# Kernel optimization log

Measured on AMD Instinct MI355X. Metric: run time of the kernel, lower is better.

## Reference

```python
import jax, jax.numpy as jnp
from jax import lax

D_MODEL = 1024
BATCH = 4
SEQ = 4096
DEPTH = 2
DEC_BATCH = 128
DEC_SEQ = 1
PAST_LEN = 8192

N_MIXERS = 2
HEAD_DIM = 64
RWKV_HEADS = D_MODEL // HEAD_DIM
DECAY_LORA = 64
AAA_LORA = 64
GATE_LORA = 128
N_MIX_VEC = 6
ATT_HEADS = D_MODEL // HEAD_DIM
KV_HEADS = 4
GROUP = ATT_HEADS // KV_HEADS
WINDOW = 128
ATT_BLOCK = 128
ROPE_DIM = HEAD_DIM // 4
ROPE_THETA = 500000.0
D_FF = 4 * D_MODEL
N_RWKV = (DEPTH + N_MIXERS - 1) // N_MIXERS
N_ATTN = DEPTH // N_MIXERS
NORM_EPS = 1e-6
LNX_EPS = 64e-5
N_ADA = 6


def rms_norm(x, g):
    xf = x.astype(jnp.float32)
    y = xf * lax.rsqrt(jnp.mean(xf * xf, axis=-1, keepdims=True) + NORM_EPS)
    return (y * g.astype(jnp.float32)).astype(x.dtype)


def ada_params(c, w, b):
    m = jax.nn.silu(c) @ w + b
    m = m.reshape(c.shape[0], N_ADA, 1, D_MODEL)
    return [m[:, i] for i in range(N_ADA)]


def pre_norm(x, g, shift, scale):
    return rms_norm(x, g) * (1 + scale) + shift


def rope_partial(x, pos):
    half = ROPE_DIM // 2
    inv_freq = ROPE_THETA ** (-jnp.arange(half, dtype=jnp.float32) / half)
    ang = pos.astype(jnp.float32)[:, None] * inv_freq[None, :]
    cos = jnp.cos(ang)[:, None, :]
    sin = jnp.sin(ang)[:, None, :]
    xf = x[..., :ROPE_DIM].astype(jnp.float32)
    x1, x2 = xf[..., :half], xf[..., half:]
    rot = jnp.concatenate([x1 * cos - x2 * sin, x2 * cos + x1 * sin], axis=-1).astype(x.dtype)
    return jnp.concatenate([rot, x[..., ROPE_DIM:]], axis=-1)


def sink_softmax(scores, sink):
    s = sink[:, :, None, None]
    m = jnp.maximum(jnp.max(scores, axis=-1, keepdims=True), s)
    p = jnp.exp(scores - m)
    return p / (jnp.sum(p, axis=-1, keepdims=True) + jnp.exp(s - m))


def sq_relu_mlp(h, w_up, w_down):
    return jnp.square(jax.nn.relu(h @ w_up)) @ w_down


def wkv7_step(state, inp):
    r_t, w_t, k_t, v_t, a_t, b_t = inp
    sa = jnp.einsum('bhij,bhj->bhi', state, a_t)
    state = (state * w_t[:, :, None, :] + sa[..., None] * b_t[:, :, None, :]
             + v_t[..., None] * k_t[:, :, None, :])
    y = jnp.einsum('bhij,bhj->bhi', state, r_t)
    return state, y


def rwkv7_time_mix(h, shift_prev, wkv_prev, mix, w_r, w_k, w_v, w_o, w0, w1, w2,
                   a0, a1, a2, g1, g2, k_k, k_a, r_k, lnx_g, lnx_b):
    B, S, D = h.shape
    H, N = RWKV_HEADS, HEAD_DIM
    f32 = jnp.float32
    prev = jnp.concatenate([shift_prev[:, None, :].astype(h.dtype), h[:, :-1]], axis=1)
    xx = prev - h
    xr, xw, xk, xv, xa, xg = [h + xx * mix[i] for i in range(N_MIX_VEC)]
    r = xr @ w_r
    k = xk @ w_k
    v = xv @ w_v
    w = -jax.nn.softplus(-(w0 + jnp.tanh(xw @ w1) @ w2)) - 0.5
    a = jax.nn.sigmoid(a0 + (xa @ a1) @ a2)
    g = jax.nn.sigmoid(xg @ g1) @ g2
    heads = lambda t: t.reshape(B, S, H, N).astype(f32)
    kk = heads(k * k_k)
    kk = kk / jnp.maximum(jnp.sqrt(jnp.sum(kk * kk, axis=-1, keepdims=True)), 1e-12)
    k = k * (1 + (a - 1) * k_a)
    r_h, k_h, v_h, a_h = heads(r), heads(k), heads(v), heads(a)
    decay = jnp.exp(-jnp.exp(heads(w)))
    seq_first = lambda t: jnp.moveaxis(t, 1, 0)
    xs = tuple(seq_first(t) for t in (r_h, decay, k_h, v_h, -kk, kk * a_h))
    state, y = lax.scan(wkv7_step, wkv_prev.astype(f32), xs)
    y = jnp.moveaxis(y, 0, 1)
    mu = jnp.mean(y, axis=-1, keepdims=True)
    var = jnp.mean(jnp.square(y - mu), axis=-1, keepdims=True)
    y = ((y - mu) * lax.rsqrt(var + LNX_EPS) * lnx_g.astype(f32).reshape(H, N)
         + lnx_b.astype(f32).reshape(H, N))
    bonus = jnp.sum(r_h * k_h * r_k.astype(f32), axis=-1, keepdims=True) * v_h
    out = ((y + bonus).reshape(B, S, D).astype(h.dtype) * g) @ w_o
    return out, h[:, -1], state.astype(wkv_prev.dtype)


def qkv_proj(h, w_qkv, b_qkv, pos):
    B, S, _ = h.shape
    qkv = h @ w_qkv + b_qkv
    nq, nk = ATT_HEADS * HEAD_DIM, KV_HEADS * HEAD_DIM
    q = qkv[..., :nq].reshape(B, S, ATT_HEADS, HEAD_DIM)
    k = qkv[..., nq:nq + nk].reshape(B, S, KV_HEADS, HEAD_DIM)
    v = qkv[..., nq + nk:].reshape(B, S, KV_HEADS, HEAD_DIM)
    return rope_partial(q, pos), rope_partial(k, pos), v


def swa_prompt(h, w_qkv, b_qkv, w_o, sink):
    B, S, _ = h.shape
    pos = jnp.arange(S, dtype=jnp.int32)
    q, k, v = qkv_proj(h, w_qkv, b_qkv, pos)
    nb = S // ATT_BLOCK
    qb = q.reshape(B, nb, ATT_BLOCK, KV_HEADS, GROUP, HEAD_DIM)
    kb = k.reshape(B, nb, ATT_BLOCK, KV_HEADS, HEAD_DIM)
    vb = v.reshape(B, nb, ATT_BLOCK, KV_HEADS, HEAD_DIM)

    def with_prev(t):
        prev = jnp.concatenate([jnp.zeros_like(t[:, :1]), t[:, :-1]], axis=1)
        return jnp.concatenate([prev, t], axis=2)

    kw, vw = with_prev(kb), with_prev(vb)
    scores = jnp.einsum('bnqkgd,bnskd->bnkgqs', qb, kw,
                        preferred_element_type=jnp.float32) * (HEAD_DIM ** -0.5)
    blk = jnp.arange(nb, dtype=jnp.int32)[:, None, None]
    qpos = blk * ATT_BLOCK + jnp.arange(ATT_BLOCK, dtype=jnp.int32)[None, :, None]
    kpos = (blk - 1) * ATT_BLOCK + jnp.arange(2 * ATT_BLOCK, dtype=jnp.int32)[None, None, :]
    mask = (kpos <= qpos) & (kpos >= qpos - WINDOW) & (kpos >= 0)
    scores = jnp.where(mask[None, :, None, None], scores, -jnp.inf)
    probs = sink_softmax(scores, sink.astype(jnp.float32).reshape(KV_HEADS, GROUP)).astype(h.dtype)
    o = jnp.einsum('bnkgqs,bnskd->bnqkgd', probs, vw).reshape(B, S, ATT_HEADS * HEAD_DIM)
    w_keep = min(WINDOW, S)
    return o @ w_o, k[:, S - w_keep:], v[:, S - w_keep:]


def swa_sample(h, k_buf, v_buf, w_qkv, b_qkv, w_o, sink):
    B, S, _ = h.shape
    W = k_buf.shape[1]
    qpos = PAST_LEN + jnp.arange(S, dtype=jnp.int32)
    q, k, v = qkv_proj(h, w_qkv, b_qkv, qpos)
    k_all = jnp.concatenate([k_buf.astype(k.dtype), k], axis=1)
    v_all = jnp.concatenate([v_buf.astype(v.dtype), v], axis=1)
    kpos = jnp.concatenate([PAST_LEN - W + jnp.arange(W, dtype=jnp.int32), qpos])
    mask = (kpos[None, :] <= qpos[:, None]) & (kpos[None, :] >= qpos[:, None] - WINDOW)
    qg = q.reshape(B, S, KV_HEADS, GROUP, HEAD_DIM)
    scores = jnp.einsum('bqkgd,bskd->bkgqs', qg, k_all,
                        preferred_element_type=jnp.float32) * (HEAD_DIM ** -0.5)
    scores = jnp.where(mask, scores, -jnp.inf)
    probs = sink_softmax(scores, sink.astype(jnp.float32).reshape(KV_HEADS, GROUP)).astype(h.dtype)
    o = jnp.einsum('bkgqs,bskd->bqkgd', probs, v_all).reshape(B, S, ATT_HEADS * HEAD_DIM)
    return o @ w_o, k_all[:, S:], v_all[:, S:]


def setup_inputs(seed: int = 0) -> dict:
    key = jax.random.key(seed)
    ks = iter(jax.random.split(key, 64))
    f32 = jnp.float32

    def nrm(shape, scale):
        return jax.random.normal(next(ks), shape, f32) * scale

    def uni(shape, lo, hi):
        return jax.random.uniform(next(ks), shape, f32, lo, hi)

    D, H, N = D_MODEL, RWKV_HEADS, HEAD_DIM
    w_buf = min(WINDOW, PAST_LEN)
    qkv_out = (ATT_HEADS + 2 * KV_HEADS) * HEAD_DIM
    return {
        'x_prompt': nrm((BATCH, SEQ, D), 1.0),
        'x_sample': nrm((DEC_BATCH, DEC_SEQ, D), 1.0),
        'c_prompt': nrm((BATCH, D), 1.0),
        'c_sample': nrm((DEC_BATCH, D), 1.0),
        'state_wkv': nrm((N_RWKV, DEC_BATCH, H, N, N), 0.3),
        'state_shift': nrm((N_RWKV, DEC_BATCH, D), 1.0),
        'cache_k': nrm((N_ATTN, DEC_BATCH, w_buf, KV_HEADS, HEAD_DIM), 1.0),
        'cache_v': nrm((N_ATTN, DEC_BATCH, w_buf, KV_HEADS, HEAD_DIM), 1.0),
        'norm1_g': 1.0 + nrm((DEPTH, D), 0.05),
        'norm2_g': 1.0 + nrm((DEPTH, D), 0.05),
        'ada_w': nrm((DEPTH, D, N_ADA * D), 0.5 * D ** -0.5),
        'ada_b': nrm((DEPTH, N_ADA * D), 0.02),
        'mlp_up': nrm((DEPTH, D, D_FF), D ** -0.5),
        'mlp_down': nrm((DEPTH, D_FF, D), D_FF ** -0.5),
        'final_g': 1.0 + nrm((D,), 0.05),
        'rw_mix': uni((N_RWKV, N_MIX_VEC, D), 0.0, 1.0),
        'rw_wr': nrm((N_RWKV, D, D), D ** -0.5),
        'rw_wk': nrm((N_RWKV, D, D), D ** -0.5),
        'rw_wv': nrm((N_RWKV, D, D), D ** -0.5),
        'rw_wo': nrm((N_RWKV, D, D), D ** -0.5),
        'rw_w0': uni((N_RWKV, D), -6.0, 1.0),
        'rw_w1': nrm((N_RWKV, D, DECAY_LORA), D ** -0.5),
        'rw_w2': nrm((N_RWKV, DECAY_LORA, D), 0.5 * DECAY_LORA ** -0.5),
        'rw_a0': nrm((N_RWKV, D), 0.5),
        'rw_a1': nrm((N_RWKV, D, AAA_LORA), D ** -0.5),
        'rw_a2': nrm((N_RWKV, AAA_LORA, D), 0.5 * AAA_LORA ** -0.5),
        'rw_g1': nrm((N_RWKV, D, GATE_LORA), D ** -0.5),
        'rw_g2': nrm((N_RWKV, GATE_LORA, D), GATE_LORA ** -0.5),
        'rw_kk': 0.85 + nrm((N_RWKV, D), 0.05),
        'rw_ka': 1.0 + nrm((N_RWKV, D), 0.05),
        'rw_rk': nrm((N_RWKV, H, N), 0.1),
        'rw_lnx_g': 1.0 + nrm((N_RWKV, D), 0.05),
        'rw_lnx_b': nrm((N_RWKV, D), 0.02),
        'at_wqkv': nrm((N_ATTN, D, qkv_out), D ** -0.5),
        'at_bqkv': nrm((N_ATTN, qkv_out), 0.02),
        'at_wo': nrm((N_ATTN, ATT_HEADS * HEAD_DIM, D), (ATT_HEADS * HEAD_DIM) ** -0.5),
        'at_sink': nrm((N_ATTN, ATT_HEADS), 1.0),
    }


def reference(x_prompt, x_sample, c_prompt, c_sample, state_wkv, state_shift, cache_k, cache_v,
              norm1_g, norm2_g, ada_w, ada_b, mlp_up, mlp_down, final_g,
              rw_mix, rw_wr, rw_wk, rw_wv, rw_wo, rw_w0, rw_w1, rw_w2, rw_a0, rw_a1, rw_a2,
              rw_g1, rw_g2, rw_kk, rw_ka, rw_rk, rw_lnx_g, rw_lnx_b,
              at_wqkv, at_bqkv, at_wo, at_sink):
    xp, xs = x_prompt, x_sample
    bp = xp.shape[0]
    wkv_p, wkv_s, sh_p, sh_s = [], [], [], []
    k_p, k_s, v_p, v_s = [], [], [], []
    for i in range(DEPTH):
        mp = ada_params(c_prompt, ada_w[i], ada_b[i])
        ms = ada_params(c_sample, ada_w[i], ada_b[i])
        hp = pre_norm(xp, norm1_g[i], mp[0], mp[1])
        hs = pre_norm(xs, norm1_g[i], ms[0], ms[1])
        j = i // N_MIXERS
        if i % N_MIXERS == 0:
            prm = (rw_mix[j], rw_wr[j], rw_wk[j], rw_wv[j], rw_wo[j], rw_w0[j], rw_w1[j], rw_w2[j],
                   rw_a0[j], rw_a1[j], rw_a2[j], rw_g1[j], rw_g2[j], rw_kk[j], rw_ka[j], rw_rk[j],
                   rw_lnx_g[j], rw_lnx_b[j])
            zero_shift = jnp.zeros((bp, D_MODEL), hp.dtype)
            zero_wkv = jnp.zeros((bp, RWKV_HEADS, HEAD_DIM, HEAD_DIM), hp.dtype)
            op, shift_new_p, wkv_new_p = rwkv7_time_mix(hp, zero_shift, zero_wkv, *prm)
            os_, shift_new_s, wkv_new_s = rwkv7_time_mix(hs, state_shift[j], state_wkv[j], *prm)
            sh_p.append(shift_new_p)
# ... rest of the reference not shown
```

## Files before the change

kernel.hip:

```cpp
#include <hip/hip_runtime.h>
#include <hip/hip_cooperative_groups.h>
#include <cstdio>
namespace cg = cooperative_groups;

typedef unsigned short u16;
typedef __attribute__((ext_vector_type(8))) short bf16x8;
typedef __attribute__((ext_vector_type(4))) float f32x4;

constexpr int NP = 16384, MROWS = 16512, MPAD = 16640;
constexpr int NTHR = 512;
constexpr size_t MEG = 1048576;
constexpr int LDH = 1088, LDU = 4160;

constexpr size_t O_Y = 0, O_WKVP = 16908288, O_WKVS = 17170432, O_SHP = 25559040, O_SHS = 25563136,
                 O_KP = 25694208, O_KS = 25825280, O_VP = 30019584, O_VS = 30150656;

constexpr size_t WT_WR = 0, WT_WK = WT_WR + 1024 * LDH, WT_WV = WT_WK + 1024 * LDH, WT_WO = WT_WV + 1024 * LDH,
                 WT_W1 = WT_WO + 1024 * LDH, WT_A1 = WT_W1 + 64 * LDH, WT_G1 = WT_A1 + 64 * LDH, WT_W2 = WT_G1 + 128 * LDH,
                 WT_A2 = WT_W2 + 65536, WT_G2 = WT_A2 + 65536, WT_UP0 = WT_G2 + 131072, WT_DN0 = WT_UP0 + 4096 * LDH,
                 WT_QKV = WT_DN0 + 1024 * LDU, WT_WO1 = WT_QKV + 1536 * LDH, WT_UP1 = WT_WO1 + 1024 * LDH,
                 WT_DN1 = WT_UP1 + 4096 * LDH, WT_END = WT_DN1 + 1024 * LDU;
constexpr size_t WS_WT = 0;
constexpr size_t WS_H = WS_WT + WT_END * 2;
constexpr size_t WS_ZR = WS_H + (size_t)MPAD * LDH * 2;
// ... 473 lines not shown
  const u16* siluc = (const u16*)(p.ws + S_SILUC);
  const u16* adawt = (const u16*)(p.ws + S_ADAWT);
  float* mod = (float*)(p.ws + WS_MOD);
  for (int t = blockIdx.x; t < 96; t += gridDim.x) {
    const int layer = t / 48, nt = t % 48;
    const int m0 = 0, n0 = nt * 128;
    const float* bias = p.ada_b + layer * 6144;
    float* mo = mod + (size_t)layer * 132 * 6144;
    gemm_tile<false>(siluc, 1024, nullptr, adawt + (size_t)layer * 6144 * LDH, LDH, 6144, 1024, m0, n0, lds, [&](EPI_ARGS) {
      EPI_FOREACH(acc, if (row < 132) {
        const float4 b4 = *(const float4*)(bias + col0);
        *(float4*)(mo + (size_t)row * 6144 + col0) = make_float4(v[0] + b4.x, v[1] + b4.y, v[2] + b4.z, v[3] + b4.w);
      })
    });
  }
}

__device__ __forceinline__ void phase_norm(const Params& p, int layer, int which, bool from_input, bool shift_out) {
  const int lane = threadIdx.x & 63, w = threadIdx.x >> 6;
  const float* mod = (const float*)(p.ws + WS_MOD);
  u16* H = (u16*)(p.ws + WS_H);
  const float* g = (which ? p.norm2_g : p.norm1_g) + layer * 1024;
  const int nw = gridDim.x * 8;
  auto xrow = [&](int row) {
    return from_input ? (row < NP ? p.x_prompt + (size_t)row * 1024 : p.x_sample + (size_t)(row - NP) * 1024)
                      : (const float*)p.out + (size_t)row * 1024;
  };
  float4 gg[4];
#pragma unroll
  for (int i = 0; i < 4; ++i) gg[i] = *(const float4*)(g + lane * 4 + 256 * i);
  int row = blockIdx.x * 8 + w;
  float4 xn[4];
  if (row < MROWS) {
    const float* xr = xrow(row);
#pragma unroll
    for (int i = 0; i < 4; ++i) xn[i] = *(const float4*)(xr + lane * 4 + 256 * i);
  }
  while (row < MROWS) {
    float4 x[4];
#pragma unroll
    for (int i = 0; i < 4; ++i) x[i] = xn[i];
    const int nrow = row + nw;
    if (nrow < MROWS) {
      const float* xr = xrow(nrow);
#pragma unroll
      for (int i = 0; i < 4; ++i) xn[i] = *(const float4*)(xr + lane * 4 + 256 * i);
    }
    const int bi = bidx_of(row);
    const float* mb = mod + ((size_t)layer * 132 + bi) * 6144;
    const float* sh = mb + (which ? 3 : 0) * 1024;
    const float* sc = mb + (which ? 4 : 1) * 1024;
    float4 s4[4], c4[4];
#pragma unroll
    for (int i = 0; i < 4; ++i) {
      s4[i] = *(const float4*)(sh + lane * 4 + 256 * i);
      c4[i] = *(const float4*)(sc + lane * 4 + 256 * i);
    }
    float ss = 0.f;
#pragma unroll
    for (int i = 0; i < 4; ++i) ss += x[i].x * x[i].x + x[i].y * x[i].y + x[i].z * x[i].z + x[i].w * x[i].w;
    ss = wavesum(ss);
    const float rs = rsqrtf(ss * (1.f / 1024.f) + 1e-6f);
    const bool so = shift_out && (row >= NP || (row & 4095) == 4095);
    float* sop = row >= NP ? p.out + O_SHS + (size_t)(row - NP) * 1024 : p.out + O_SHP + (size_t)(row >> 12) * 1024;
#pragma unroll
    for (int i = 0; i < 4; ++i) {
      const int c = lane * 4 + 256 * i;
      float4 h;
      h.x = x[i].x * rs * gg[i].x * (1.f + c4[i].x) + s4[i].x;
      h.y = x[i].y * rs * gg[i].y * (1.f + c4[i].y) + s4[i].y;
      h.z = x[i].z * rs * gg[i].z * (1.f + c4[i].z) + s4[i].z;
      h.w = x[i].w * rs * gg[i].w * (1.f + c4[i].w) + s4[i].w;
      uint2 pk;
      pk.x = pack2(h.x, h.y);
      pk.y = pack2(h.z, h.w);
      *(uint2*)(H + (size_t)row * LDH + c) = pk;
      if (so) *(float4*)(sop + c) = h;
      if (from_input && row >= NP) *(float4*)(p.out + (size_t)row * 1024 + c) = x[i];
    }
    row = nrow;
  }
}

__device__ __forceinline__ void phase_final(const Params& p) {
  const int lane = threadIdx.x & 63, w = threadIdx.x >> 6;
  const int nw = gridDim.x * 8;
  for (int row = blockIdx.x * 8 + w; row < MROWS; row += nw) {
    float* xr = p.out + (size_t)row * 1024;
    float4 x[4];
    float ss = 0.f;
#pragma unroll
    for (int i = 0; i < 4; ++i) {
      x[i] = *(const float4*)(xr + lane * 4 + 256 * i);
      ss += x[i].x * x[i].x + x[i].y * x[i].y + x[i].z * x[i].z + x[i].w * x[i].w;
    }
    ss = wavesum(ss);
    const float rs = rsqrtf(ss * (1.f / 1024.f) + 1e-6f);
#pragma unroll
    for (int i = 0; i < 4; ++i) {
      const int c = lane * 4 + 256 * i;
      float4 gg = *(const float4*)(p.final_g + c);
      float4 h;
      h.x = x[i].x * rs * gg.x;
      h.y = x[i].y * rs * gg.y;
      h.z = x[i].z * rs * gg.z;
      h.w = x[i].w * rs * gg.w;
      *(float4*)(xr + c) = h;
    }
  }
}

__device__ __forceinline__ void phase_rwkv_proj(const Params& p, char* lds) {
  const u16* H = (const u16*)(p.ws + WS_H);
  const u16* wt = (const u16*)(p.ws + WS_WT);
  u16* R = (u16*)(p.ws + S_R);
  u16* Kk = (u16*)(p.ws + S_K);
  u16* V = (u16*)(p.ws + S_V);
  u16* WH = (u16*)(p.ws + S_WH);
  u16* AH = (u16*)(p.ws + S_AH);
  u16* GH = (u16*)(p.ws + S_GH);
  for (int t = blockIdx.x; t < 65 * 27; t += gridDim.x) {
    const int mt = t / 27, j = t % 27;
    const int m0 = mt * 256;
    int kind, n0, N, mixi;
    const u16* Bt;
    if (j < 8) { kind = 0; n0 = j * 128; N = 1024; mixi = 0; Bt = wt + WT_WR; }
    else if (j < 16) { kind = 1; n0 = (j - 8) * 128; N = 1024; mixi = 2; Bt = wt + WT_WK; }
    else if (j < 24) { kind = 2; n0 = (j - 16) * 128; N = 1024; mixi = 3; Bt = wt + WT_WV; }
    else if (j == 24) { kind = 3; n0 = 0; N = 64; mixi = 1; Bt = wt + WT_W1; }
    else if (j == 25) { kind = 4; n0 = 0; N = 64; mixi = 4; Bt = wt + WT_A1; }
    else { kind = 5; n0 = 0; N = 128; mixi = 5; Bt = wt + WT_G1; }
    gemm_tile<true>(H, LDH, p.rw_mix + mixi * 1024, Bt, LDH, N, 1024, m0, n0, lds, [&](EPI_ARGS) {
      u16* dst = kind == 0 ? R : kind == 1 ? Kk : kind == 2 ? V : kind == 3 ? WH : kind == 4 ? AH : GH;
      const int ld = kind < 3 ? 1024 : (kind == 5 ? 128 : 64);
      EPI_FOREACH(acc, if (row < MROWS && col0 < ld) {
        f32x4 o = v;
        if (kind == 3) {
          _Pragma("unroll") for (int q = 0; q < 4; ++q) o[q] = 1.f - 2.f / (__expf(2.f * v[q]) + 1.f);
        } else if (kind == 5) {
          _Pragma("unroll") for (int q = 0; q < 4; ++q) o[q] = sigmoidf_(v[q]);
        }
        *(uint2*)(dst + (size_t)row * ld + col0) = pack4(o);
      })
    });
  }
}

__device__ __forceinline__ void phase_rwkv_lora2(const Params& p, char* lds) {
  const u16* wt = (const u16*)(p.ws + WS_WT);
  const u16* WH = (const u16*)(p.ws + S_WH);
  const u16* AH = (const u16*)(p.ws + S_AH);
  u16* EW = (u16*)(p.ws + S_EW);
  u16* Aa = (u16*)(p.ws + S_A);
  for (int t = blockIdx.x; t < 65 * 16; t += gridDim.x) {
    const int mt = t >> 4, j = t & 15;
    const int m0 = mt * 256, n0 = (j & 7) * 128;
    const bool isw = j < 8;
    gemm_tile<false>(isw ? WH : AH, 64, nullptr, wt + (isw ? WT_W2 : WT_A2), 64, 1024, 64, m0, n0, lds, [&](EPI_ARGS) {
      const float* b0 = isw ? p.rw_w0 : p.rw_a0;
      EPI_FOREACH(acc, if (row < MROWS) {
        const float4 b4 = *(const float4*)(b0 + col0);
        const float s0 = sigmoidf_(v[0] + b4.x), s1 = sigmoidf_(v[1] + b4.y), s2 = sigmoidf_(v[2] + b4.z), s3 = sigmoidf_(v[3] + b4.w);
        if (isw) {
          const float c = 0.6065306597126334f;
          uint2 o;
          o.x = (unsigned)f2h(c * s0) | ((unsigned)f2h(c * s1) << 16);
          o.y = (unsigned)f2h(c * s2) | ((unsigned)f2h(c * s3) << 16);
          *(uint2*)(EW + (size_t)row * 1024 + col0) = o;
        } else {
          uint2 o;
          o.x = pack2(s0, s1);
          o.y = pack2(s2, s3);
          *(uint2*)(Aa + (size_t)row * 1024 + col0) = o;
        }
      })
    });
  }
}

constexpr int RING_TS = 344;
constexpr int RING_BUF = 16 * RING_TS;

__device__ __forceinline__ void phase_scan(const Params& p, char* lds) {
  const int tid = threadIdx.x, lane = tid & 63, w = tid >> 6;
  const u16* R = (const u16*)(p.ws + S_R);
  const u16* Kk = (const u16*)(p.ws + S_K);
  const u16* V = (const u16*)(p.ws + S_V);
  const u16* EW = (const u16*)(p.ws + S_EW);
  const u16* Aa = (const u16*)(p.ws + S_A);
  u16* Y = (u16*)(p.ws + WS_H);
  float* RK = (float*)(p.ws + WS_RK);
  float* ring = (float*)lds;
  float* ybuf = (float*)(lds + 2 * RING_BUF * 4);
  for (int item = blockIdx.x; item < 256; item += gridDim.x) {
    const int chain = item >> 2, qr = item & 3, b = chain >> 4, h = chain & 15;
    const size_t rowbase = (size_t)b * 4096;
    __syncthreads();
    if (tid >= 256) {
      const int pt = tid - 256, tok = pt >> 4, cq = pt & 15;
      const int ch = h * 64 + cq * 4;
      const float4 kk4 = *(const float4*)(p.rw_kk + ch), ka4 = *(const float4*)(p.rw_ka + ch), rk4 = *(const float4*)(p.rw_rk + ch);
      struct PS {
        uint2 rr, rk_, rv, ra_, re;
      };
      PS S0, S1;
      auto pload = [&](PS& S, int c) {
        const size_t off = (rowbase + (size_t)c * 16 + tok) * 1024 + ch;
        S.rr = *(const uint2*)(R + off);
        S.rk_ = *(const uint2*)(Kk + off);
        S.rv = *(const uint2*)(V + off);
        S.ra_ = *(const uint2*)(Aa + off);
        S.re = *(const uint2*)(EW + off);
      };
      auto pproc = [&](PS& S, int c) {
        const uint2 rr = S.rr, rk_ = S.rk_, rv = S.rv, ra_ = S.ra_, re = S.re;
        float rf[4] = {bflo(rr.x), bfhi(rr.x), bflo(rr.y), bfhi(rr.y)};
        float kf[4] = {bflo(rk_.x), bfhi(rk_.x), bflo(rk_.y), bfhi(rk_.y)};
        float vf[4] = {bflo(rv.x), bfhi(rv.x), bflo(rv.y), bfhi(rv.y)};
        float af[4] = {bflo(ra_.x), bfhi(ra_.x), bflo(ra_.y), bfhi(ra_.y)};
        float ef[4] = {h2f((u16)(re.x & 0xffff)), h2f((u16)(re.x >> 16)), h2f((u16)(re.y & 0xffff)), h2f((u16)(re.y >> 16))};
        const float kkw[4] = {kk4.x, kk4.y, kk4.z, kk4.w}, kaw[4] = {ka4.x, ka4.y, ka4.z, ka4.w}, rkw[4] = {rk4.x, rk4.y, rk4.z, rk4.w};
        float kkr[4], kp[4], ss = 0.f, rks = 0.f;
#pragma unroll
        for (int j = 0; j < 4; ++j) {
          kkr[j] = kf[j] * kkw[j];
          ss += kkr[j] * kkr[j];
          kp[j] = kf[j] * (1.f + (af[j] - 1.f) * kaw[j]);
          rks += rf[j] * kp[j] * rkw[j];
        }
        ss = rowsum16(ss);
        rks = rowsum16(rks);
        const float inv = 1.f / fmaxf(sqrtf(ss), 1e-12f);
        float* slot = ring + (c & 1) * RING_BUF + tok * RING_TS;
        float am[4], dc[4], bm[4], wr[4], br = 0.f, kr = 0.f;
#pragma unroll
        for (int j = 0; j < 4; ++j) {
          am[j] = -kkr[j] * inv;
          dc[j] = __expf(-ef[j]);
          bm[j] = kkr[j] * inv * af[j];
          wr[j] = dc[j] * rf[j];
          br += bm[j] * rf[j];
          kr += kp[j] * rf[j];
        }
        br = rowsum16(br);
        kr = rowsum16(kr);
        *(float4*)(slot + cq * 4) = make_float4(am[0], am[1], am[2], am[3]);
        *(float4*)(slot + 64 + cq * 4) = make_float4(dc[0], dc[1], dc[2], dc[3]);
        *(float4*)(slot + 128 + cq * 4) = make_float4(bm[0], bm[1], bm[2], bm[3]);
        *(float4*)(slot + 192 + cq * 4) = make_float4(kp[0], kp[1], kp[2], kp[3]);
        *(float4*)(slot + 256 + cq * 4) = make_float4(wr[0], wr[1], wr[2], wr[3]);
        if (cq == 0) *(float2*)(slot + 336) = make_float2(br, kr);
        if ((cq >> 2) == qr) *(float4*)(slot + 320 + (cq & 3) * 4) = make_float4(vf[0], vf[1], vf[2], vf[3]);
        if (cq == 0 && qr == 0) RK[(rowbase + (size_t)c * 16 + tok) * 16 + h] = rks;
      };
      pload(S0, 0);
      pproc(S0, 0);
      pload(S1, 1);
      pload(S0, 2);
      BAR_SYNC();
#pragma unroll 1
      for (int c = 0; c < 256; c += 2) {
        pproc(S1, c + 1);
        if (c + 3 < 256) pload(S1, c + 3);
        BAR_SYNC();
        if (c + 2 < 256) pproc(S0, c + 2);
        if (c + 4 < 256) pload(S0, c + 4);
        BAR_SYNC();
      }
    } else {
      const int rl = tid >> 4, cgp = tid & 15;
      float s0 = 0.f, s1 = 0.f, s2 = 0.f, s3 = 0.f;
      BAR_SYNC();
      for (int c = 0; c < 256; ++c) {
        if (c > 0) {
          const float yv = ybuf[((c - 1) & 1) * 256 + tid];
          Y[(rowbase + (size_t)(c - 1) * 16 + rl) * LDH + h * 64 + qr * 16 + cgp] = f2bf(yv);
        }
        const float* bufp = ring + (c & 1) * RING_BUF;
        float* yb = ybuf + (c & 1) * 256;
        struct SV {
          float4 a, w, b, k, wr;
          float v;
          float2 bk;
        };
        auto ldstep = [&](const float* slot) {
          SV r;
          r.a = *(const float4*)(slot + cgp * 4);
          r.w = *(const float4*)(slot + 64 + cgp * 4);
          r.b = *(const float4*)(slot + 128 + cgp * 4);
          r.k = *(const float4*)(slot + 192 + cgp * 4);
          r.wr = *(const float4*)(slot + 256 + cgp * 4);
          r.v = slot[320 + rl];
          r.bk = *(const float2*)(slot + 336);
          return r;
        };
        SV cur = ldstep(bufp);
#pragma unroll
        for (int tk = 0; tk < 16; ++tk) {
          SV nxt = cur;
          if (tk + 1 < 16) nxt = ldstep(bufp + (tk + 1) * RING_TS);
          float sa = s0 * cur.a.x + s1 * cur.a.y + s2 * cur.a.z + s3 * cur.a.w;
          float yw = s0 * cur.wr.x + s1 * cur.wr.y + s2 * cur.wr.z + s3 * cur.wr.w;
          const float t0 = s0 * cur.w.x + cur.v * cur.k.x;
          const float t1 = s1 * cur.w.y + cur.v * cur.k.y;
          const float t2 = s2 * cur.w.z + cur.v * cur.k.z;
          const float t3 = s3 * cur.w.w + cur.v * cur.k.w;
          sa = rowsum16(sa);
          yw = rowsum16(yw);
          s0 = t0 + sa * cur.b.x;
          s1 = t1 + sa * cur.b.y;
          s2 = t2 + sa * cur.b.z;
          s3 = t3 + sa * cur.b.w;
          const float y = yw + sa * cur.bk.x + cur.v * cur.bk.y;
          if (cgp == 0) yb[tk * 16 + rl] = y;
          cur = nxt;
        }
        BAR_SYNC();
      }
      {
        const float yv = ybuf[(255 & 1) * 256 + tid];
        Y[(rowbase + (size_t)255 * 16 + rl) * LDH + h * 64 + qr * 16 + cgp] = f2bf(yv);
      }
      float* wo = p.out + O_WKVP + (((size_t)(b * 16 + h) * 64) + qr * 16 + rl) * 64 + cgp * 4;
      *(float4*)wo = make_float4(s0, s1, s2, s3);
    }
  }
  float* sl = (float*)lds;
  for (int chain = blockIdx.x; chain < 2048; chain += gridDim.x) {
    const int b = chain >> 4, h = chain & 15;
    const size_t row = (size_t)NP + b;
    __syncthreads();
    if (w == 0) {
      const int ch = h * 64 + lane;
      const size_t off = row * 1024 + ch;
      const float rf = bf2f(R[off]), kf = bf2f(Kk[off]), vf = bf2f(V[off]), af = bf2f(Aa[off]), ef = h2f(EW[off]);
      const float kkr = kf * p.rw_kk[ch];
      const float ss = wavesum(kkr * kkr);
      const float inv = 1.f / fmaxf(sqrtf(ss), 1e-12f);
      const float kp = kf * (1.f + (af - 1.f) * p.rw_ka[ch]);
      const float rks = wavesum(rf * kp * p.rw_rk[ch]);
      sl[lane] = -kkr * inv;
      sl[64 + lane] = __expf(-ef);
      sl[128 + lane] = kkr * inv * af;
      sl[192 + lane] = kp;
      sl[256 + lane] = rf;
      sl[320 + lane] = vf;
      if (lane == 0) RK[row * 16 + h] = rks;
    }
    __syncthreads();
    const int i = tid >> 3, c8 = tid & 7;
    const float* sp = p.state_wkv + (((size_t)(b * 16 + h) * 64) + i) * 64 + c8 * 8;
    float4 sA = *(const float4*)sp, sB = *(const float4*)(sp + 4);
    float s[8] = {sA.x, sA.y, sA.z, sA.w, sB.x, sB.y, sB.z, sB.w};
    float sa = 0.f;
#pragma unroll
    for (int j = 0; j < 8; ++j) sa += s[j] * sl[c8 * 8 + j];
    sa += __shfl_xor(sa, 1);
    sa += __shfl_xor(sa, 2);
    sa += __shfl_xor(sa, 4);
    const float vv = sl[320 + i];
    float y = 0.f;
#pragma unroll
    for (int j = 0; j < 8; ++j) {
      const int cj = c8 * 8 + j;
      s[j] = s[j] * sl[64 + cj] + sa * sl[128 + cj] + vv * sl[192 + cj];
      y += s[j] * sl[256 + cj];
    }
    y += __shfl_xor(y, 1);
    y += __shfl_xor(y, 2);
    y += __shfl_xor(y, 4);
    float* wo = p.out + O_WKVS + (((size_t)(b * 16 + h) * 64) + i) * 64 + c8 * 8;
    *(float4*)wo = make_float4(s[0], s[1], s[2], s[3]);
    *(float4*)(wo + 4) = make_float4(s[4], s[5], s[6], s[7]);
    if (c8 == 0) Y[row * LDH + h * 64 + i] = f2bf(y);
  }
}

__device__ __forceinline__ void phase_gate(const Params& p, char* lds) {
  const u16* wt = (const u16*)(p.ws + WS_WT);
  const u16* GH = (const u16*)(p.ws + S_GH);
  const u16* V = (const u16*)(p.ws + S_V);
  const float* RK = (const float*)(p.ws + WS_RK);
  u16* Y = (u16*)(p.ws + WS_H);
  for (int t = blockIdx.x; t < 65 * 8; t += gridDim.x) {
    const int mt = t >> 3, nt = t & 7;
    const int m0 = mt * 256, n0 = nt * 128;
    gemm_tile<false>(GH, 128, nullptr, wt + WT_G2, 128, 1024, 128, m0, n0, lds, [&](EPI_ARGS) {
      const int hh = (n0 + wn * 64) >> 6;
#pragma unroll
      for (int mi = 0; mi < 8; ++mi) {
        const int row = m0 + wm * 128 + mi * 16 + lr;
        const int rowc = row < MROWS ? row : MROWS - 1;
        float yv[4][4];
        float sum = 0.f;
#pragma unroll
        for (int ni = 0; ni < 4; ++ni) {
          const uint2 yy = *(const uint2*)(Y + (size_t)rowc * LDH + hh * 64 + ni * 16 + lg * 4);
          yv[ni][0] = bflo(yy.x); yv[ni][1] = bfhi(yy.x); yv[ni][2] = bflo(yy.y); yv[ni][3] = bfhi(yy.y);
          sum += yv[ni][0] + yv[ni][1] + yv[ni][2] + yv[ni][3];
        }
        sum += __shfl_xor(sum, 16);
        sum += __shfl_xor(sum, 32);
        const float mu = sum * (1.f / 64.f);
        float vs = 0.f;
#pragma unroll
        for (int ni = 0; ni < 4; ++ni)
#pragma unroll
          for (int q = 0; q < 4; ++q) {
            const float d = yv[ni][q] - mu;
            vs += d * d;
          }
        vs += __shfl_xor(vs, 16);
        vs += __shfl_xor(vs, 32);
        const float rstd = rsqrtf(vs * (1.f / 64.f) + 64e-5f);
        const float rk = RK[(size_t)rowc * 16 + hh];
#pragma unroll
        for (int ni = 0; ni < 4; ++ni) {
          const int col0 = hh * 64 + ni * 16 + lg * 4;
          const uint2 vv = *(const uint2*)(V + (size_t)rowc * 1024 + col0);
          const float vf[4] = {bflo(vv.x), bfhi(vv.x), bflo(vv.y), bfhi(vv.y)};
          const float4 g4 = *(const float4*)(p.rw_lnx_g + col0), b4 = *(const float4*)(p.rw_lnx_b + col0);
          const float gg[4] = {g4.x, g4.y, g4.z, g4.w}, bb[4] = {b4.x, b4.y, b4.z, b4.w};
          f32x4 o;
#pragma unroll
          for (int q = 0; q < 4; ++q) o[q] = ((yv[ni][q] - mu) * rstd * gg[q] + bb[q] + rk * vf[q]) * acc[mi][ni][q];
          if (row < MROWS) *(uint2*)(Y + (size_t)row * LDH + col0) = pack4(o);
        }
        __builtin_amdgcn_sched_barrier(0);
      }
    });
  }
}

__device__ __forceinline__ void phase_oproj(const Params& p, char* lds, const u16* A, int K, const u16* Bt, int layer, int gidx, bool first) {
  const int ldab = K == 1024 ? LDH : LDU;
  const float* mod = (const float*)(p.ws + WS_MOD);
  for (int u = blockIdx.x; u < 320; u += gridDim.x) {
    const bool split = u >= 256;
    const int s = u - 256;
    const int m0 = split ? NP : (u >> 2) * 256, n0 = (split ? (s & 3) : (u & 3)) * 256;
    const int klen = split ? (K >> 4) : K, kbeg = split ? (s >> 2) * klen : 0;
    gemm_tile256(A + kbeg, ldab, Bt + kbeg, ldab, klen, m0, n0, lds, split, [&](EPI_ARGS) {
      EPI_FOREACH(acc, if (row < MROWS) {
        const float4 gt = *(const float4*)(mod + ((size_t)layer * 132 + bidx_of(row)) * 6144 + gidx * 1024 + col0);
        float* xp = p.out + (size_t)row * 1024 + col0;
        if (split) {
          unsafeAtomicAdd(xp + 0, gt.x * v[0]);
          unsafeAtomicAdd(xp + 1, gt.y * v[1]);
          unsafeAtomicAdd(xp + 2, gt.z * v[2]);
          unsafeAtomicAdd(xp + 3, gt.w * v[3]);
        } else {
          const float* xi = first ? p.x_prompt + (size_t)row * 1024 + col0 : xp;
          const float4 xo = *(const float4*)xi;
          *(float4*)xp = make_float4(xo.x + gt.x * v[0], xo.y + gt.y * v[1], xo.z + gt.z * v[2], xo.w + gt.w * v[3]);
        }
      })
    });
  }
}

__device__ __forceinline__ void phase_up(const Params& p, char* lds, const u16* Bt) {
  const u16* H = (const u16*)(p.ws + WS_H);
  u16* UP = (u16*)(p.ws + S_UP);
  for (int t = blockIdx.x; t < 65 * 16; t += gridDim.x) {
    const int mt = t >> 4, nt = t & 15;
    const int m0 = mt * 256, n0 = nt * 256;
    gemm_tile256(H, LDH, Bt, LDH, 1024, m0, n0, lds, mt == 64, [&](EPI_ARGS) {
      EPI_FOREACH(acc, if (row < MROWS) {
        f32x4 o;
        _Pragma("unroll") for (int q = 0; q < 4; ++q) {
          const float rl = fmaxf(v[q], 0.f);
          o[q] = rl * rl;
        }
        *(uint2*)(UP + (size_t)row * LDU + col0) = pack4(o);
      })
    });
  }
}

__device__ __forceinline__ void phase_qkv(const Params& p, char* lds) {
  const u16* H = (const u16*)(p.ws + WS_H);
  const u16* wt = (const u16*)(p.ws + WS_WT);
  const float* tab = (const float*)(p.ws + WS_TAB);
  u16* Qb = (u16*)(p.ws + S_Q);
  u16* Kb = (u16*)(p.ws + S_KB);
  u16* Vt = (u16*)(p.ws + S_VT);
  for (int t = blockIdx.x; t < 65 * 12; t += gridDim.x) {
    const int mt = t / 12, nt = t % 12;
    const int m0 = mt * 256, n0 = nt * 128;
    gemm_tile<false>(H, LDH, nullptr, wt + WT_QKV, LDH, 1536, 1024, m0, n0, lds, [&](EPI_ARGS) {
      const int hc0 = n0 + wn * 64;
#pragma unroll
      for (int mi = 0; mi < 8; ++mi) {
        const int row = m0 + wm * 128 + mi * 16 + lr;
        const bool valid = row < MROWS;
        const bool isp = row < NP;
        const int pos = row & 4095;
        const int bq = isp ? (row >> 12) : (row - NP);
        const int posidx = isp ? pos : 4096;
#pragma unroll
        for (int ni = 0; ni < 4; ++ni) {
          const int col0 = hc0 + ni * 16 + lg * 4;
          const float4 b4 = *(const float4*)(p.at_bqkv + col0);
          f32x4 v = acc[mi][ni];
          v[0] += b4.x; v[1] += b4.y; v[2] += b4.z; v[3] += b4.w;
          if (ni == 0 && hc0 < 1280) {
            const float* tp = tab + (size_t)posidx * 16 + (lg & 1) * 8;
            const float4 t0 = *(const float4*)tp, t1 = *(const float4*)(tp + 4);
            const float cs[4] = {t0.x, t0.z, t1.x, t1.z}, sn[4] = {t0.y, t0.w, t1.y, t1.w};
#pragma unroll
            for (int q = 0; q < 4; ++q) {
              const float pv = __shfl_xor(v[q], 32);
              v[q] = (lg < 2) ? (v[q] * cs[q] - pv * sn[q]) : (v[q] * cs[q] + pv * sn[q]);
            }
          }
          if (valid) {
            if (hc0 < 1024) {
              *(uint2*)(Qb + (size_t)row * 1024 + col0) = pack4(v);
            } else if (hc0 < 1280) {
              const int c2 = col0 - 1024;
              *(uint2*)(Kb + (size_t)row * 256 + c2) = pack4(v);
              if (isp) {
                if (pos >= 3968) *(float4*)(p.out + O_KP + ((size_t)(bq * 128 + pos - 3968)) * 256 + c2) = make_float4(v[0], v[1], v[2], v[3]);
              } else {
                *(float4*)(p.out + O_KS + ((size_t)(bq * 128 + 127)) * 256 + c2) = make_float4(v[0], v[1], v[2], v[3]);
              }
            } else {
              const int c3 = col0 - 1280;
              if (isp) {
                u16* vp = Vt + ((size_t)(bq * 4 + (c3 >> 6)) * 64 + (c3 & 63)) * 4096 + pos;
#pragma unroll
                for (int q = 0; q < 4; ++q) vp[(size_t)q * 4096] = f2bf(v[q]);
                if (pos >= 3968) *(float4*)(p.out + O_VP + ((size_t)(bq * 128 + pos - 3968)) * 256 + c3) = make_float4(v[0], v[1], v[2], v[3]);
              } else {
                *(float4*)(p.out + O_VS + ((size_t)(bq * 128 + 127)) * 256 + c3) = make_float4(v[0], v[1], v[2], v[3]);
              }
            }
          }
        }
        __builtin_amdgcn_sched_barrier(0);
      }
    });
  }
}

constexpr int AT_KS = 0, AT_VS = 36864, AT_PS = 36864 + 35840, AT_PW = 5376;

__device__ __forceinline__ void phase_attn(const Params& p, char* lds) {
  const int tid = threadIdx.x, lane = tid & 63, w = tid >> 6, lr = lane & 15, lg = lane >> 4;
  const u16* Qb = (const u16*)(p.ws + S_Q);
  const u16* Kb = (const u16*)(p.ws + S_KB);
  const u16* Vt = (const u16*)(p.ws + S_VT);
  u16* O = (u16*)(p.ws + S_O);
  char* Ks = lds + AT_KS;
  char* Vs = lds + AT_VS;
  char* Ps = lds + AT_PS + w * AT_PW;
  for (int u = blockIdx.x; u < 512; u += gridDim.x) {
    const int b = u >> 7, n = (u >> 2) & 31, kvh = u & 3;
    bf16x8 qfa[4][2];
    {
      const int g_ = w >> 1, hf_ = w & 1, qh_ = kvh * 4 + g_;
#pragma unroll
      for (int i = 0; i < 4; ++i) {
        const size_t tok = (size_t)b * 4096 + n * 128 + hf_ * 64 + i * 16 + lr;
        qfa[i][0] = *(const bf16x8*)(Qb + tok * 1024 + qh_ * 64 + lg * 8);
        qfa[i][1] = *(const bf16x8*)(Qb + tok * 1024 + qh_ * 64 + 32 + lg * 8);
      }
    }
    __syncthreads();
#pragma unroll
    for (int i = 0; i < 4; ++i) {
      const int c = tid + 512 * i;
      {
        const int key = c >> 3, kc = c & 7;
        const int pos = n * 128 - 128 + key;
        uint4 v = {0u, 0u, 0u, 0u};
        if (pos >= 0) v = *(const uint4*)(Kb + ((size_t)b * 4096 + pos) * 256 + kvh * 64 + kc * 8);
        *(uint4*)(Ks + key * 144 + kc * 16) = v;
      }
      {
        const int d = c >> 5, kc = c & 31;
        const int pos0 = n * 128 - 128 + kc * 8;
        uint4 v = {0u, 0u, 0u, 0u};
        if (pos0 >= 0) v = *(const uint4*)(Vt + ((size_t)(b * 4 + kvh) * 64 + d) * 4096 + pos0);
        *(uint4*)(Vs + d * 560 + kc * 16) = v;
      }
    }
    if (tid < 192) {
      const int d = tid / 3, c = tid % 3;
      *(uint4*)(Vs + d * 560 + 512 + c * 16) = uint4{0u, 0u, 0u, 0u};
    }
    {
      const int prow = lane >> 2, pc = 144 + (lane & 3) * 4;
      *(uint2*)(Ps + prow * 336 + pc * 2) = uint2{0u, 0u};
    }
    __syncthreads();
    const int g = w >> 1, hf = w & 1;
    const int qh = kvh * 4 + g;
    const float sink = p.at_sink[qh];
#pragma unroll
    for (int i = 0; i < 4; ++i) {
      const int q0 = hf * 64 + i * 16;
      const bf16x8 qf0 = qfa[i][0];
      const bf16x8 qf1 = qfa[i][1];
      f32x4 s[9];
#pragma unroll
      for (int j = 0; j < 9; ++j) {
        const char* kp = Ks + (q0 + j * 16 + lr) * 144 + lg * 16;
        const bf16x8 k0 = *(const bf16x8*)kp;
        const bf16x8 k1 = *(const bf16x8*)(kp + 64);
        f32x4 z = {0.f, 0.f, 0.f, 0.f};
        z = __builtin_amdgcn_mfma_f32_16x16x32_bf16(qf0, k0, z, 0, 0, 0);
        z = __builtin_amdgcn_mfma_f32_16x16x32_bf16(qf1, k1, z, 0, 0, 0);
        s[j] = z;
      }
      float mx[4], sum[4];
#pragma unroll
      for (int r = 0; r < 4; ++r) {
        const int ql = lg * 4 + r;
        float m = sink;
#pragma unroll
        for (int j = 0; j < 9; ++j) {
          float v = s[j][r] * 0.125f;
          bool ok = true;
          if (j == 0) ok = (lr >= ql);
          if (j == 8) ok = (lr <= ql);
          if (n == 0 && (q0 + j * 16 + lr) < 128) ok = false;
          v = ok ? v : -INFINITY;
          s[j][r] = v;
          m = fmaxf(m, v);
        }
        mx[r] = rowmax16(m);
      }
#pragma unroll
      for (int r = 0; r < 4; ++r) {
        float sm = 0.f;
#pragma unroll
        for (int j = 0; j < 9; ++j) {
          const float e = __expf(s[j][r] - mx[r]);
          s[j][r] = e;
          sm += e;
        }
        sm = rowsum16(sm);
// ... 175 lines not shown
```

Measured before the change: 2.316 ms.

## Process RWKV scan two tokens per step and widen gate/QKV/LoRA GEMM tiles

Producer threads in the prompt WKV scan now precompute combined coefficients for pairs of tokens (products of decays, cross terms and dot products). The serial consumer loop then advances the state two tokens per iteration with fewer dependent row reductions. Each pair writes per-lane partial outputs, which are summed when Y is written. Separately, the LoRA2, gate and QKV GEMMs switch to 256-wide N tiles through gemm_tile256 with a last-tile flag. This halves tile count but may reduce parallelism, and it raises LDS and register use.

```diff
diff --git a/kernel.hip b/kernel.hip
--- a/kernel.hip
+++ b/kernel.hip
@@ -649,11 +649,11 @@
   const u16* AH = (const u16*)(p.ws + S_AH);
   u16* EW = (u16*)(p.ws + S_EW);
   u16* Aa = (u16*)(p.ws + S_A);
-  for (int t = blockIdx.x; t < 65 * 16; t += gridDim.x) {
-    const int mt = t >> 4, j = t & 15;
-    const int m0 = mt * 256, n0 = (j & 7) * 128;
-    const bool isw = j < 8;
-    gemm_tile<false>(isw ? WH : AH, 64, nullptr, wt + (isw ? WT_W2 : WT_A2), 64, 1024, 64, m0, n0, lds, [&](EPI_ARGS) {
+  for (int t = blockIdx.x; t < 65 * 8; t += gridDim.x) {
+    const int mt = t >> 3, j = t & 7;
+    const int m0 = mt * 256, n0 = (j & 3) * 256;
+    const bool isw = j < 4;
+    gemm_tile256(isw ? WH : AH, 64, wt + (isw ? WT_W2 : WT_A2), 64, 64, m0, n0, lds, mt == 64, [&](EPI_ARGS) {
       const float* b0 = isw ? p.rw_w0 : p.rw_a0;
       EPI_FOREACH(acc, if (row < MROWS) {
         const float4 b4 = *(const float4*)(b0 + col0);
@@ -675,8 +675,8 @@
   }
 }
 
-constexpr int RING_TS = 344;
-constexpr int RING_BUF = 16 * RING_TS;
+constexpr int PAIR_TS = 624;
+constexpr int PAIR_BUF = 8 * PAIR_TS;
 
 __device__ __forceinline__ void phase_scan(const Params& p, char* lds) {
   const int tid = threadIdx.x, lane = tid & 63, w = tid >> 6;
@@ -688,80 +688,139 @@
   u16* Y = (u16*)(p.ws + WS_H);
   float* RK = (float*)(p.ws + WS_RK);
   float* ring = (float*)lds;
-  float* ybuf = (float*)(lds + 2 * RING_BUF * 4);
+  float* ybuf = (float*)(lds + 2 * PAIR_BUF * 4);
   for (int item = blockIdx.x; item < 256; item += gridDim.x) {
     const int chain = item >> 2, qr = item & 3, b = chain >> 4, h = chain & 15;
     const size_t rowbase = (size_t)b * 4096;
     __syncthreads();
     if (tid >= 256) {
-      const int pt = tid - 256, tok = pt >> 4, cq = pt & 15;
+      const int pt = tid - 256, grp = pt >> 7, pair = (pt & 127) >> 4, cq = pt & 15;
       const int ch = h * 64 + cq * 4;
       const float4 kk4 = *(const float4*)(p.rw_kk + ch), ka4 = *(const float4*)(p.rw_ka + ch), rk4 = *(const float4*)(p.rw_rk + ch);
       struct PS {
-        uint2 rr, rk_, rv, ra_, re;
+        uint2 rr[2], rk_[2], rv[2], ra_[2], re[2];
       };
       PS S0, S1;
-      auto pload = [&](PS& S, int c) {
-        const size_t off = (rowbase + (size_t)c * 16 + tok) * 1024 + ch;
-        S.rr = *(const uint2*)(R + off);
-        S.rk_ = *(const uint2*)(Kk + off);
-        S.rv = *(const uint2*)(V + off);
-        S.ra_ = *(const uint2*)(Aa + off);
-        S.re = *(const uint2*)(EW + off);
+      auto pload = [&](PS& S, int c) __attribute__((always_inline)) {
+#pragma unroll
+        for (int q = 0; q < 2; ++q) {
+          const size_t off = (rowbase + (size_t)c * 16 + pair * 2 + q) * 1024 + ch;
+          S.rr[q] = *(const uint2*)(R + off);
+          S.rk_[q] = *(const uint2*)(Kk + off);
+          S.rv[q] = *(const uint2*)(V + off);
+          S.ra_[q] = *(const uint2*)(Aa + off);
+          S.re[q] = *(const uint2*)(EW + off);
+        }
       };
-      auto pproc = [&](PS& S, int c) {
-        const uint2 rr = S.rr, rk_ = S.rk_, rv = S.rv, ra_ = S.ra_, re = S.re;
-        float rf[4] = {bflo(rr.x), bfhi(rr.x), bflo(rr.y), bfhi(rr.y)};
-        float kf[4] = {bflo(rk_.x), bfhi(rk_.x), bflo(rk_.y), bfhi(rk_.y)};
-        float vf[4] = {bflo(rv.x), bfhi(rv.x), bflo(rv.y), bfhi(rv.y)};
-        float af[4] = {bflo(ra_.x), bfhi(ra_.x), bflo(ra_.y), bfhi(ra_.y)};
-        float ef[4] = {h2f((u16)(re.x & 0xffff)), h2f((u16)(re.x >> 16)), h2f((u16)(re.y & 0xffff)), h2f((u16)(re.y >> 16))};
+      auto pproc = [&](PS& S, int c) __attribute__((always_inline)) {
         const float kkw[4] = {kk4.x, kk4.y, kk4.z, kk4.w}, kaw[4] = {ka4.x, ka4.y, ka4.z, ka4.w}, rkw[4] = {rk4.x, rk4.y, rk4.z, rk4.w};
-        float kkr[4], kp[4], ss = 0.f, rks = 0.f;
+        float am[2][4], dc[2][4], bm[2][4], kp[2][4], rf[2][4], vf[2][4];
+#pragma unroll
+        for (int q = 0; q < 2; ++q) {
+          const uint2 rr = S.rr[q], rk_ = S.rk_[q], rv = S.rv[q], ra_ = S.ra_[q], re = S.re[q];
+          const float rfx[4] = {bflo(rr.x), bfhi(rr.x), bflo(rr.y), bfhi(rr.y)};
+          const float kf[4] = {bflo(rk_.x), bfhi(rk_.x), bflo(rk_.y), bfhi(rk_.y)};
+          const float vfx[4] = {bflo(rv.x), bfhi(rv.x), bflo(rv.y), bfhi(rv.y)};
+          const float af[4] = {bflo(ra_.x), bfhi(ra_.x), bflo(ra_.y), bfhi(ra_.y)};
+          const float ef[4] = {h2f((u16)(re.x & 0xffff)), h2f((u16)(re.x >> 16)), h2f((u16)(re.y & 0xffff)), h2f((u16)(re.y >> 16))};
+          float kkr[4], ss = 0.f, rks = 0.f;
+#pragma unroll
+          for (int j = 0; j < 4; ++j) {
+            kkr[j] = kf[j] * kkw[j];
+            ss += kkr[j] * kkr[j];
+            kp[q][j] = kf[j] * (1.f + (af[j] - 1.f) * kaw[j]);
+            rks += rfx[j] * kp[q][j] * rkw[j];
+            rf[q][j] = rfx[j];
+            vf[q][j] = vfx[j];
+          }
+          ss = rowsum16(ss);
+          rks = rowsum16(rks);
+          const float inv = 1.f / fmaxf(sqrtf(ss), 1e-12f);
+#pragma unroll
+          for (int j = 0; j < 4; ++j) {
+            am[q][j] = -kkr[j] * inv;
+            dc[q][j] = __expf(-ef[j]);
+            bm[q][j] = kkr[j] * inv * af[j];
+          }
+          if (cq == 0 && qr == 0) RK[(rowbase + (size_t)c * 16 + pair * 2 + q) * 16 + h] = rks;
+        }
+        float aw[4], w12[4], b1w[4], k1w[4], wr1[4], wr2[4];
+        float cba = 0.f, cka = 0.f, br1 = 0.f, kr1 = 0.f, br12 = 0.f, kr12 = 0.f, br2 = 0.f, kr2 = 0.f;
 #pragma unroll
         for (int j = 0; j < 4; ++j) {
-          kkr[j] = kf[j] * kkw[j];
-          ss += kkr[j] * kkr[j];
-          kp[j] = kf[j] * (1.f + (af[j] - 1.f) * kaw[j]);
-          rks += rf[j] * kp[j] * rkw[j];
-        }
-        ss = rowsum16(ss);
-        rks = rowsum16(rks);
-        const float inv = 1.f / fmaxf(sqrtf(ss), 1e-12f);
-        float* slot = ring + (c & 1) * RING_BUF + tok * RING_TS;
-        float am[4], dc[4], bm[4], wr[4], br = 0.f, kr = 0.f;
-#pragma unroll
-        for (int j = 0; j < 4; ++j) {
-          am[j] = -kkr[j] * inv;
-          dc[j] = __expf(-ef[j]);
-          bm[j] = kkr[j] * inv * af[j];
-          wr[j] = dc[j] * rf[j];
-          br += bm[j] * rf[j];
-          kr += kp[j] * rf[j];
-        }
-        br = rowsum16(br);
-        kr = rowsum16(kr);
-        *(float4*)(slot + cq * 4) = make_float4(am[0], am[1], am[2], am[3]);
-        *(float4*)(slot + 64 + cq * 4) = make_float4(dc[0], dc[1], dc[2], dc[3]);
-        *(float4*)(slot + 128 + cq * 4) = make_float4(bm[0], bm[1], bm[2], bm[3]);
-        *(float4*)(slot + 192 + cq * 4) = make_float4(kp[0], kp[1], kp[2], kp[3]);
-        *(float4*)(slot + 256 + cq * 4) = make_float4(wr[0], wr[1], wr[2], wr[3]);
-        if (cq == 0) *(float2*)(slot + 336) = make_float2(br, kr);
-        if ((cq >> 2) == qr) *(float4*)(slot + 320 + (cq & 3) * 4) = make_float4(vf[0], vf[1], vf[2], vf[3]);
-        if (cq == 0 && qr == 0) RK[(rowbase + (size_t)c * 16 + tok) * 16 + h] = rks;
+          aw[j] = dc[0][j] * am[1][j];
+          w12[j] = dc[0][j] * dc[1][j];
+          b1w[j] = bm[0][j] * dc[1][j];
+          k1w[j] = kp[0][j] * dc[1][j];
+          wr1[j] = dc[0][j] * rf[0][j];
+          wr2[j] = w12[j] * rf[1][j];
+          cba += bm[0][j] * am[1][j];
+          cka += kp[0][j] * am[1][j];
+          br1 += bm[0][j] * rf[0][j];
+          kr1 += kp[0][j] * rf[0][j];
+          br12 += b1w[j] * rf[1][j];
+          kr12 += k1w[j] * rf[1][j];
+          br2 += bm[1][j] * rf[1][j];
+          kr2 += kp[1][j] * rf[1][j];
+        }
+        cba = rowsum16(cba);
+        cka = rowsum16(cka);
+        br1 = rowsum16(br1);
+        kr1 = rowsum16(kr1);
+        br12 = rowsum16(br12);
+        kr12 = rowsum16(kr12);
+        br2 = rowsum16(br2);
+        kr2 = rowsum16(kr2);
+        float* slot = ring + (c & 1) * PAIR_BUF + pair * PAIR_TS;
+        *(float4*)(slot + cq * 4) = make_float4(am[0][0], am[0][1], am[0][2], am[0][3]);
+        *(float4*)(slot + 64 + cq * 4) = make_float4(aw[0], aw[1], aw[2], aw[3]);
+        *(float4*)(slot + 128 + cq * 4) = make_float4(w12[0], w12[1], w12[2], w12[3]);
+        *(float4*)(slot + 192 + cq * 4) = make_float4(b1w[0], b1w[1], b1w[2], b1w[3]);
+        *(float4*)(slot + 256 + cq * 4) = make_float4(k1w[0], k1w[1], k1w[2], k1w[3]);
+        *(float4*)(slot + 320 + cq * 4) = make_float4(bm[1][0], bm[1][1], bm[1][2], bm[1][3]);
+        *(float4*)(slot + 384 + cq * 4) = make_float4(kp[1][0], kp[1][1], kp[1][2], kp[1][3]);
+        *(float4*)(slot + 448 + cq * 4) = make_float4(wr1[0], wr1[1], wr1[2], wr1[3]);
+        *(float4*)(slot + 512 + cq * 4) = make_float4(wr2[0], wr2[1], wr2[2], wr2[3]);
+        if ((cq >> 2) == qr) {
+          *(float4*)(slot + 576 + (cq & 3) * 4) = make_float4(vf[0][0], vf[0][1], vf[0][2], vf[0][3]);
+          *(float4*)(slot + 592 + (cq & 3) * 4) = make_float4(vf[1][0], vf[1][1], vf[1][2], vf[1][3]);
+        }
+        if (cq == 0) {
+          *(float4*)(slot + 608) = make_float4(cba, cka, br1, kr1);
+          *(float4*)(slot + 612) = make_float4(br12, kr12, br2, kr2);
+        }
       };
-      pload(S0, 0);
-      pproc(S0, 0);
-      pload(S1, 1);
-      pload(S0, 2);
+      if (grp == 0) {
+        pload(S0, 0);
+        pproc(S0, 0);
+        pload(S1, 2);
+        pload(S0, 4);
+      } else {
+        pload(S0, 1);
+        pload(S1, 3);
+      }
       BAR_SYNC();
 #pragma unroll 1
-      for (int c = 0; c < 256; c += 2) {
-        pproc(S1, c + 1);
-        if (c + 3 < 256) pload(S1, c + 3);
+      for (int c = 0; c < 256; c += 4) {
+        if (grp == 1) {
+          pproc(S0, c + 1);
+          if (c + 5 < 256) pload(S0, c + 5);
+        }
         BAR_SYNC();
-        if (c + 2 < 256) pproc(S0, c + 2);
-        if (c + 4 < 256) pload(S0, c + 4);
+        if (grp == 0) {
+          pproc(S1, c + 2);
+          if (c + 6 < 256) pload(S1, c + 6);
+        }
+        BAR_SYNC();
+        if (grp == 1) {
+          pproc(S1, c + 3);
+          if (c + 7 < 256) pload(S1, c + 7);
+        }
+        BAR_SYNC();
+        if (grp == 0) {
+          if (c + 4 < 256) pproc(S0, c + 4);
+          if (c + 8 < 256) pload(S0, c + 8);
+        }
         BAR_SYNC();
       }
     } else {
@@ -770,52 +829,65 @@
       BAR_SYNC();
       for (int c = 0; c < 256; ++c) {
         if (c > 0) {
-          const float yv = ybuf[((c - 1) & 1) * 256 + tid];
+          const float4* yp = (const float4*)(ybuf + ((c - 1) & 1) * 4096 + tid * 16);
+          const float4 y0 = yp[0], y1 = yp[1], y2 = yp[2], y3 = yp[3];
+          const float yv = ((y0.x + y0.y) + (y0.z + y0.w)) + ((y1.x + y1.y) + (y1.z + y1.w)) + ((y2.x + y2.y) + (y2.z + y2.w)) + ((y3.x + y3.y) + (y3.z + y3.w));
           Y[(rowbase + (size_t)(c - 1) * 16 + rl) * LDH + h * 64 + qr * 16 + cgp] = f2bf(yv);
         }
-        const float* bufp = ring + (c & 1) * RING_BUF;
-        float* yb = ybuf + (c & 1) * 256;
-        struct SV {
-          float4 a, w, b, k, wr;
-          float v;
-          float2 bk;
+        const float* bufp = ring + (c & 1) * PAIR_BUF;
+        float* yb = ybuf + (c & 1) * 4096;
+        struct PV {
+          float4 a1, aw, w12, b1w, k1w, b2, k2, wr1, wr2, sc0, sc1;
+          float v1, v2;
         };
-        auto ldstep = [&](const float* slot) {
-          SV r;
-          r.a = *(const float4*)(slot + cgp * 4);
-          r.w = *(const float4*)(slot + 64 + cgp * 4);
-          r.b = *(const float4*)(slot + 128 + cgp * 4);
-          r.k = *(const float4*)(slot + 192 + cgp * 4);
-          r.wr = *(const float4*)(slot + 256 + cgp * 4);
-          r.v = slot[320 + rl];
-          r.bk = *(const float2*)(slot + 336);
+        auto ldpair = [&](const float* slot) __attribute__((always_inline)) {
+          PV r;
+          r.a1 = *(const float4*)(slot + cgp * 4);
+          r.aw = *(const float4*)(slot + 64 + cgp * 4);
+          r.w12 = *(const float4*)(slot + 128 + cgp * 4);
+          r.b1w = *(const float4*)(slot + 192 + cgp * 4);
+          r.k1w = *(const float4*)(slot + 256 + cgp * 4);
+          r.b2 = *(const float4*)(slot + 320 + cgp * 4);
+          r.k2 = *(const float4*)(slot + 384 + cgp * 4);
+          r.wr1 = *(const float4*)(slot + 448 + cgp * 4);
+          r.wr2 = *(const float4*)(slot + 512 + cgp * 4);
+          r.v1 = slot[576 + rl];
+          r.v2 = slot[592 + rl];
+          r.sc0 = *(const float4*)(slot + 608);
+          r.sc1 = *(const float4*)(slot + 612);
           return r;
         };
-        SV cur = ldstep(bufp);
-#pragma unroll
-        for (int tk = 0; tk < 16; ++tk) {
-          SV nxt = cur;
-          if (tk + 1 < 16) nxt = ldstep(bufp + (tk + 1) * RING_TS);
-          float sa = s0 * cur.a.x + s1 * cur.a.y + s2 * cur.a.z + s3 * cur.a.w;
-          float yw = s0 * cur.wr.x + s1 * cur.wr.y + s2 * cur.wr.z + s3 * cur.wr.w;
-          const float t0 = s0 * cur.w.x + cur.v * cur.k.x;
-          const float t1 = s1 * cur.w.y + cur.v * cur.k.y;
-          const float t2 = s2 * cur.w.z + cur.v * cur.k.z;
-          const float t3 = s3 * cur.w.w + cur.v * cur.k.w;
-          sa = rowsum16(sa);
-          yw = rowsum16(yw);
-          s0 = t0 + sa * cur.b.x;
-          s1 = t1 + sa * cur.b.y;
-          s2 = t2 + sa * cur.b.z;
-          s3 = t3 + sa * cur.b.w;
-          const float y = yw + sa * cur.bk.x + cur.v * cur.bk.y;
-          if (cgp == 0) yb[tk * 16 + rl] = y;
+        PV cur = ldpair(bufp);
+#pragma unroll
+        for (int pr = 0; pr < 8; ++pr) {
+          PV nxt = cur;
+          if (pr + 1 < 8) nxt = ldpair(bufp + (pr + 1) * PAIR_TS);
+          float d1 = s0 * cur.a1.x + s1 * cur.a1.y + s2 * cur.a1.z + s3 * cur.a1.w;
+          float d2 = s0 * cur.aw.x + s1 * cur.aw.y + s2 * cur.aw.z + s3 * cur.aw.w;
+          const float e1 = s0 * cur.wr1.x + s1 * cur.wr1.y + s2 * cur.wr1.z + s3 * cur.wr1.w;
+          const float e2 = s0 * cur.wr2.x + s1 * cur.wr2.y + s2 * cur.wr2.z + s3 * cur.wr2.w;
+          const float t0 = s0 * cur.w12.x + cur.v1 * cur.k1w.x + cur.v2 * cur.k2.x;
+          const float t1 = s1 * cur.w12.y + cur.v1 * cur.k1w.y + cur.v2 * cur.k2.y;
+          const float t2 = s2 * cur.w12.z + cur.v1 * cur.k1w.z + cur.v2 * cur.k2.z;
+          const float t3 = s3 * cur.w12.w + cur.v1 * cur.k1w.w + cur.v2 * cur.k2.w;
+          d1 = rowsum16(d1);
+          d2 = rowsum16(d2);
+          const float sa1 = d1;
+          const float sa2 = d2 + sa1 * cur.sc0.x + cur.v1 * cur.sc0.y;
+          s0 = t0 + sa1 * cur.b1w.x + sa2 * cur.b2.x;
+          s1 = t1 + sa1 * cur.b1w.y + sa2 * cur.b2.y;
+          s2 = t2 + sa1 * cur.b1w.z + sa2 * cur.b2.z;
+          s3 = t3 + sa1 * cur.b1w.w + sa2 * cur.b2.w;
+          yb[(2 * pr) * 256 + tid] = e1 + 0.0625f * (sa1 * cur.sc0.z + cur.v1 * cur.sc0.w);
+          yb[(2 * pr + 1) * 256 + tid] = e2 + 0.0625f * (sa1 * cur.sc1.x + cur.v1 * cur.sc1.y + sa2 * cur.sc1.z + cur.v2 * cur.sc1.w);
           cur = nxt;
         }
         BAR_SYNC();
       }
       {
-        const float yv = ybuf[(255 & 1) * 256 + tid];
+        const float4* yp = (const float4*)(ybuf + (255 & 1) * 4096 + tid * 16);
+        const float4 y0 = yp[0], y1 = yp[1], y2 = yp[2], y3 = yp[3];
+        const float yv = ((y0.x + y0.y) + (y0.z + y0.w)) + ((y1.x + y1.y) + (y1.z + y1.w)) + ((y2.x + y2.y) + (y2.z + y2.w)) + ((y3.x + y3.y) + (y3.z + y3.w));
         Y[(rowbase + (size_t)255 * 16 + rl) * LDH + h * 64 + qr * 16 + cgp] = f2bf(yv);
       }
       float* wo = p.out + O_WKVP + (((size_t)(b * 16 + h) * 64) + qr * 16 + rl) * 64 + cgp * 4;
@@ -879,10 +951,10 @@
   const u16* V = (const u16*)(p.ws + S_V);
   const float* RK = (const float*)(p.ws + WS_RK);
   u16* Y = (u16*)(p.ws + WS_H);
-  for (int t = blockIdx.x; t < 65 * 8; t += gridDim.x) {
-    const int mt = t >> 3, nt = t & 7;
-    const int m0 = mt * 256, n0 = nt * 128;
-    gemm_tile<false>(GH, 128, nullptr, wt + WT_G2, 128, 1024, 128, m0, n0, lds, [&](EPI_ARGS) {
+  for (int t = blockIdx.x; t < 65 * 4; t += gridDim.x) {
+    const int mt = t >> 2, nt = t & 3;
+    const int m0 = mt * 256, n0 = nt * 256;
+    gemm_tile256(GH, 128, wt + WT_G2, 128, 128, m0, n0, lds, mt == 64, [&](EPI_ARGS) {
       const int hh = (n0 + wn * 64) >> 6;
 #pragma unroll
       for (int mi = 0; mi < 8; ++mi) {
@@ -982,10 +1054,10 @@
   u16* Qb = (u16*)(p.ws + S_Q);
   u16* Kb = (u16*)(p.ws + S_KB);
   u16* Vt = (u16*)(p.ws + S_VT);
-  for (int t = blockIdx.x; t < 65 * 12; t += gridDim.x) {
-    const int mt = t / 12, nt = t % 12;
-    const int m0 = mt * 256, n0 = nt * 128;
-    gemm_tile<false>(H, LDH, nullptr, wt + WT_QKV, LDH, 1536, 1024, m0, n0, lds, [&](EPI_ARGS) {
+  for (int t = blockIdx.x; t < 65 * 6; t += gridDim.x) {
+    const int mt = t / 6, nt = t % 6;
+    const int m0 = mt * 256, n0 = nt * 256;
+    gemm_tile256(H, LDH, wt + WT_QKV, LDH, 1024, m0, n0, lds, mt == 64, [&](EPI_ARGS) {
       const int hc0 = n0 + wn * 64;
 #pragma unroll
       for (int mi = 0; mi < 8; ++mi) {
```

After: 2.240 ms. 1.03x faster.
